# Optimization experiments

Hardware: AMD Instinct MI355X
Metric: run time of the kernel (lower is better)

Reference implementation:

```python
import math
import jax, jax.numpy as jnp
from jax import lax
import numpy as np

D_MODEL = 1024
BATCH = 8
SEQ = 4096
DEPTH = 2
DEC_BATCH = 8
DEC_SEQ = 64

CHUNK = 64
N_META = 16
EPS = 1e-6
F32 = jnp.float32

SSD_HEADS = 8
SSD_HEAD_DIM = 64
SSD_INNER = SSD_HEADS * SSD_HEAD_DIM
SSD_GROUPS = 2
SSD_STATE = 128
SSD_CONV = 4
SSD_CONV_DIM = SSD_INNER + 2 * SSD_GROUPS * SSD_STATE
SSD_IN = SSD_INNER + SSD_CONV_DIM + SSD_HEADS

RW_HEADS = 8
RW_HEAD_DIM = 64
RW_DIM = RW_HEADS * RW_HEAD_DIM
RW_DECAY_LORA = 64
RW_A_LORA = 64
RW_GATE_LORA = 128
RW_IN = 3 * RW_DIM + RW_DECAY_LORA + RW_A_LORA + RW_GATE_LORA
RW_GN_EPS = 64e-5

HG_HEADS = 4
HG_KEY = 128
HG_VAL = 128
HG_KDIM = HG_HEADS * HG_KEY
HG_VDIM = HG_HEADS * HG_VAL
HG_IN = 2 * HG_KDIM + 2 * HG_VDIM

D_MIX = SSD_INNER + RW_DIM + HG_VDIM
N_IN = SSD_IN + RW_IN + HG_IN
D_FF = -(-8 * D_MODEL // (3 * 256)) * 256
EXP_CLAMP = 60.0


def _split(a, sizes):
    return jnp.split(a, np.cumsum(sizes)[:-1].tolist(), axis=-1)


def _rmsnorm(x, w):
    xf = x.astype(F32)
    y = xf * lax.rsqrt(jnp.mean(jnp.square(xf), -1, keepdims=True) + EPS)
    return (y * w.astype(F32)).astype(x.dtype)


def _group_rmsnorm(x, w, n_groups):
    shp = x.shape
    xf = x.astype(F32).reshape(shp[:-1] + (n_groups, shp[-1] // n_groups))
    y = xf * lax.rsqrt(jnp.mean(jnp.square(xf), -1, keepdims=True) + EPS)
    return y.reshape(shp) * w.astype(F32)


def _group_layernorm(x, w, b, n_groups, eps):
    shp = x.shape
    xf = x.astype(F32).reshape(shp[:-1] + (n_groups, shp[-1] // n_groups))
    mu = jnp.mean(xf, -1, keepdims=True)
    var = jnp.mean(jnp.square(xf - mu), -1, keepdims=True)
    y = (xf - mu) * lax.rsqrt(var + eps)
    return y.reshape(shp) * w.astype(F32) + b.astype(F32)


def _masked_exp(diff, mask):
    return jnp.where(mask, jnp.exp(jnp.where(mask, diff, 0.0)), 0.0)


def _causal_conv(u, buf, w, b):
    up = jnp.concatenate([buf.astype(u.dtype), u], axis=1)
    T = u.shape[1]
    y = sum(up[:, j:j + T] * w[j] for j in range(SSD_CONV)) + b
    return jax.nn.silu(y), up[:, -(SSD_CONV - 1):]


def _token_shift(u, prev, mu):
    shifted = jnp.concatenate([prev[:, None].astype(u.dtype), u[:, :-1]], axis=1)
    return u + (shifted - u) * mu, u[:, -1]


def _ssd_chunk_scan(x, loga, Bm, Cm, h0, chunk):
    b, T = x.shape[:2]
    n = T // chunk
    R = SSD_HEADS // SSD_GROUPS
    mask = jnp.tril(jnp.ones((chunk, chunk), bool))[None, :, :, None, None]

    def blocks(a):
        return jnp.moveaxis(a.astype(F32).reshape((b, n, chunk) + a.shape[2:]), 1, 0)

    def step(h, inp):
        xc, ac, bc, cc = inp
        xg = xc.reshape(b, chunk, SSD_GROUPS, R, SSD_HEAD_DIM)
        cum = jnp.cumsum(ac, axis=1).reshape(b, chunk, SSD_GROUPS, R)
        L = _masked_exp(cum[:, :, None] - cum[:, None], mask)
        cb = jnp.einsum('bign,bjgn->bijg', cc, bc)
        y = jnp.einsum('bijgr,bjgrp->bigrp', L * cb[..., None], xg)
        y = y + jnp.einsum('bign,bgrpn->bigrp', cc, h) * jnp.exp(cum)[..., None]
        h = h * jnp.exp(cum[:, -1])[..., None, None] + jnp.einsum(
            'bjgrp,bjgn->bgrpn', xg * jnp.exp(cum[:, -1:] - cum)[..., None], bc)
        return h, y

    hg0 = h0.astype(F32).reshape(b, SSD_GROUPS, R, SSD_HEAD_DIM, SSD_STATE)
    hT, ys = lax.scan(step, hg0, (blocks(x), blocks(loga), blocks(Bm), blocks(Cm)))
    y = jnp.moveaxis(ys, 0, 1).reshape(b, T, SSD_HEADS, SSD_HEAD_DIM)
    return y, hT.reshape(b, SSD_HEADS, SSD_HEAD_DIM, SSD_STATE)


def _gla_chunk_scan(q, k, v, logf, S0, chunk):
    b, T, H, K = q.shape
    n = T // chunk
    mask = jnp.tril(jnp.ones((chunk, chunk), bool))[None, :, :, None, None]

    def blocks(a):
        return jnp.moveaxis(a.astype(F32).reshape((b, n, chunk) + a.shape[2:]), 1, 0)

    def step(S, inp):
        qc, kc, vc, fc = inp
        cum = jnp.cumsum(fc, axis=1)
        dec = _masked_exp(cum[:, :, None] - cum[:, None], mask)
        A = jnp.einsum('bijhk,bjhk->bijh', dec * qc[:, :, None], kc)
        o = jnp.einsum('bijh,bjhv->bihv', A, vc) + jnp.einsum('bihk,bhkv->bihv', qc * jnp.exp(cum), S)
        S = S * jnp.exp(cum[:, -1])[..., None] + jnp.einsum(
            'bjhk,bjhv->bhkv', kc * jnp.exp(cum[:, -1:] - cum), vc)
        return S, o

    ST, os_ = lax.scan(step, S0.astype(F32), tuple(blocks(a) for a in (q, k, v, logf)))
    return jnp.moveaxis(os_, 0, 1).reshape(b, T, H, v.shape[-1]), ST


def _rwkv7_scan(r, w, k, v, a, bb, S0):
    def step(S, inp):
        rt, wt, kt, vt, at, bt = inp
        sa = jnp.einsum('bhvk,bhk->bhv', S, at)
        S = S * wt[:, :, None, :] + sa[..., None] * bt[:, :, None, :] + vt[..., None] * kt[:, :, None, :]
        return S, jnp.einsum('bhvk,bhk->bhv', S, rt)

    xs = tuple(jnp.moveaxis(t.astype(F32), 1, 0) for t in (r, w, k, v, a, bb))
    ST, outs = lax.scan(step, S0.astype(F32), xs)
    return jnp.moveaxis(outs, 0, 1), ST


def _run_segments(scan_fn, arrays, state, segs):
    outs, start = [], 0
    for length, chunk in segs:
        y, state = scan_fn(*[a[:, start:start + length] for a in arrays], state, chunk)
        outs.append(y)
        start += length
    return jnp.concatenate(outs, axis=1), state


def _lower_bounds(logits):
    s = jax.nn.softmax(logits.astype(F32), axis=0)
    return jnp.cumsum(s, axis=0) - s[0]


def _mixer(h, l, ssm0, conv0, rw0, shift0, hg0, segs, p):
    b, T, _ = h.shape
    proj = jnp.einsum('btd,dn->btn', h, p['w_in'][l])
    z, xbc, dt_raw, rw_in, hg_in = _split(proj, [SSD_INNER, SSD_CONV_DIM, SSD_HEADS, RW_IN, HG_IN])

    xbc, conv_new = _causal_conv(xbc, conv0, p['conv_w'][l], p['conv_b'][l])
    xs, Bm, Cm = _split(xbc.astype(F32), [SSD_INNER, SSD_GROUPS * SSD_STATE, SSD_GROUPS * SSD_STATE])
    dt = jax.nn.softplus(dt_raw.astype(F32) + p['dt_bias'][l])
    loga = -jnp.exp(p['a_log'][l].astype(F32)) * dt
    xh = xs.reshape(b, T, SSD_HEADS, SSD_HEAD_DIM)
    y_ssd, ssm_new = _run_segments(
        _ssd_chunk_scan,
        (xh * dt[..., None], loga, Bm.reshape(b, T, SSD_GROUPS, SSD_STATE), Cm.reshape(b, T, SSD_GROUPS, SSD_STATE)),
        ssm0, segs)
    y_ssd = (y_ssd + p['d_skip'][l][:, None] * xh).reshape(b, T, SSD_INNER)
    y_ssd = _group_rmsnorm(y_ssd * jax.nn.silu(z.astype(F32)), p['ssd_norm_w'][l], SSD_GROUPS)

    rw_in, shift_new = _token_shift(rw_in, shift0, p['rw_mu'][l])
    r, k, v, xw, xa, xg = _split(rw_in.astype(F32), [RW_DIM] * 3 + [RW_DECAY_LORA, RW_A_LORA, RW_GATE_LORA])
    logw = -jax.nn.softplus(-(p['rw_w0'][l] + jnp.tanh(xw) @ p['rw_w2'][l])) - 0.5
    decay = jnp.exp(-jnp.exp(logw))
    a = jax.nn.sigmoid(p['rw_a0'][l] + xa @ p['rw_a2'][l])
    g = jax.nn.sigmoid(xg) @ p['rw_g2'][l]
    heads = lambda t: t.reshape(b, T, RW_HEADS, RW_HEAD_DIM)
    kk = heads(k * p['rw_kk'][l])
    kk = kk * lax.rsqrt(jnp.sum(kk * kk, -1, keepdims=True) + 1e-12)
    k = k * (1.0 + (a - 1.0) * p['rw_ka'][l])
    rh, kh, vh, ah = heads(r), heads(k), heads(v), heads(a)
    o_rw, rw_new = _rwkv7_scan(rh, heads(decay), kh, vh, -kk, kk * ah, rw0)
    o_rw = _group_layernorm(o_rw.reshape(b, T, RW_DIM), p['rw_lnx_w'][l], p['rw_lnx_b'][l], RW_HEADS, RW_GN_EPS)
    bonus = jnp.sum(rh * kh * p['rw_rk'][l].reshape(RW_HEADS, RW_HEAD_DIM), -1, keepdims=True) * vh
    y_rw = (o_rw + bonus.reshape(b, T, RW_DIM)) * g

    q, fz, inp, gg = _split(hg_in.astype(F32), [HG_KDIM, HG_KDIM, HG_VDIM, HG_VDIM])
    lb = _lower_bounds(p['hg_lb_logits'])[l]
    logf = jax.nn.log_sigmoid(fz) + jnp.log1p(lb * jnp.exp(jnp.minimum(-fz, EXP_CLAMP)))
    kg = (1.0 - lb) * jax.nn.sigmoid(-fz)
    hk = lambda t: t.reshape(b, T, HG_HEADS, HG_KEY)
    o_hg, hg_new = _run_segments(
        _gla_chunk_scan, (hk(q), hk(kg), inp.reshape(b, T, HG_HEADS, HG_VAL), hk(logf)), hg0, segs)
    y_hg = _group_rmsnorm(o_hg.reshape(b, T, HG_VDIM), p['hg_norm_w'][l], HG_HEADS) * jax.nn.silu(gg)

    y = jnp.concatenate([y_ssd, y_rw, y_hg], axis=-1).astype(h.dtype)
    out = jnp.einsum('btm,md->btd', y, p['w_out'][l])
    dt_ = h.dtype
    return out, (ssm_new.astype(dt_), conv_new.astype(dt_), rw_new.astype(dt_),
                 shift_new.astype(dt_), hg_new.astype(dt_))


def _swiglu(h, wg, wu, wd):
    return (jax.nn.silu(h @ wg) * (h @ wu)) @ wd


def _trunk(x, states, segs, p):
    new = [[] for _ in range(5)]
    for l in range(DEPTH):
        st = [s[l] for s in states]
        m, ns = _mixer(_rmsnorm(x, p['norm1_w'][l]), l, *st, segs, p)
        x = x + m
        x = x + _swiglu(_rmsnorm(x, p['norm2_w'][l]), p['w_gate'][l], p['w_up'][l], p['w_down'][l])
        for lst, s in zip(new, ns):
            lst.append(s)
    return _rmsnorm(x, p['final_norm_w']), [jnp.stack(lst) for lst in new]


def setup_inputs(seed: int = 0) -> dict:
    k = jax.random.split(jax.random.key(seed), 40)

    def nrm(i, shape, scale):
        return jax.random.normal(k[i], shape, jnp.float32) * scale

    L = DEPTH
    dt0 = jnp.exp(jax.random.uniform(k[12], (L, SSD_HEADS), jnp.float32, math.log(1e-3), math.log(1e-1)))
    return {
        'x_prompt': nrm(0, (BATCH, SEQ, D_MODEL), 1.0),
        'x_sample': nrm(1, (DEC_BATCH, DEC_SEQ, D_MODEL), 1.0),
        'state_ssm': nrm(2, (L, DEC_BATCH, SSD_HEADS, SSD_HEAD_DIM, SSD_STATE), 0.1),
        'state_conv': nrm(3, (L, DEC_BATCH, SSD_CONV - 1, SSD_CONV_DIM), 1.0),
        'state_rwkv': nrm(4, (L, DEC_BATCH, RW_HEADS, RW_HEAD_DIM, RW_HEAD_DIM), 0.1),
        'state_shift': nrm(5, (L, DEC_BATCH, RW_IN), 1.0),
# ... rest of the reference not shown
```

## Files before the change

kernel.hip:

```cpp
#include <hip/hip_runtime.h>
#include <hip/hip_bf16.h>
#include <hip/hip_cooperative_groups.h>
#include <cstdio>
namespace cg = cooperative_groups;

#ifndef MEGA
#define MEGA 1
#endif

typedef unsigned short u16;
using bf16x8 = __attribute__((ext_vector_type(8))) short;
using f32x16 = __attribute__((ext_vector_type(16))) float;
using f32x4v = __attribute__((ext_vector_type(4))) float;

constexpr int DM = 1024;
constexpr int M_TOT = 33408;
constexpr int M_PROMPT = 32896;
constexpr int T_P = 4112;
constexpr int LDP = 5376;
constexpr int N_IN = 5384;
constexpr int D_FF = 2816;
constexpr int NBLK16 = M_TOT / 16;
constexpr int C_Z = 0, C_R = 512, C_GG = 1024, C_XBC = 1536, C_K = 2560, C_V = 3072, C_XW = 3584, C_XA = 3648,
              C_XG = 3712, C_Q = 3840, C_F = 4352, C_I = 4864;
constexpr long O_YP = 0, O_YS = 33554432, O_PSSM = 34078720, O_PCONV = 35127296, O_PRWKV = 35176448,
               O_PSHIFT = 35700736, O_PHGRN = 35729408, O_SSSM = 36777984, O_SCONV = 37826560,
               O_SRWKV = 37875712, O_SSHIFT = 38400000, O_SHGRN = 38428672;

constexpr long OFF_W1T = 0, OFF_WOT = 5505024, OFF_WGU = 7077888, OFF_WDT = 12845056, OFF_W2T = 15728640, OFF_A2T = 15761408, OFF_G2T = 15794176, WB_TOTAL = 15859712;
constexpr long FOFF_RS = 0, FOFF_DTRAW = 33408, FOFF_RKS = 300672, FB_TOTAL = 567936;
struct Params {
  const float *x_prompt, *x_sample, *state_ssm, *state_conv, *state_rwkv, *state_shift, *state_hgrn, *meta,
      *norm1_w, *w_in, *conv_w, *conv_b, *dt_bias, *a_log, *d_skip, *ssd_norm_w, *rw_mu, *rw_w0, *rw_w2, *rw_a0,
      *rw_a2, *rw_g2, *rw_kk, *rw_ka, *rw_rk, *rw_lnx_w, *rw_lnx_b, *hg_lb, *hg_norm_w, *w_out, *norm2_w, *w_gate,
      *w_up, *w_down, *final_w;
  float* out;
  u16 *XB, *PROJ, *WB, *BND, *BND2, *ORW, *RWX;
  float *FB;
  unsigned* bar;
};

typedef __bf16 bf16x2_t __attribute__((ext_vector_type(2)));
typedef float f32x2_t __attribute__((ext_vector_type(2)));
__device__ __forceinline__ unsigned cvt2bf(float a, float b) {
  f32x2_t v = {a, b};
  bf16x2_t r = __builtin_convertvector(v, bf16x2_t);
  return __builtin_bit_cast(unsigned, r);
}
__device__ __forceinline__ u16 f2bf(float f) { return (u16)(cvt2bf(f, f) & 0xffffu); }
__device__ __forceinline__ float bf2f(u16 h) { return __uint_as_float(((unsigned)h) << 16); }
__device__ __forceinline__ float frcp_(float x) { return __builtin_amdgcn_rcpf(x); }
__device__ __forceinline__ float sigmoidf_(float x) { return frcp_(1.f + __expf(-x)); }
__device__ __forceinline__ float siluf_(float x) { return x * frcp_(1.f + __expf(-x)); }
// ... 187 lines not shown
      const int tid = opaque_tid();
#pragma unroll 4
      for (int i = 0; i < 16; ++i) {
        int e = v * 4096 + i * 256 + tid;
        if (e < 32768) {
          int n = e >> 6, k = e & 63;
          (p.WB + OFF_W2T)[e] = f2bf(p.rw_w2[(long)l * 64 * 512 + k * 512 + n]);
        } else if (e < 65536) {
          int e2 = e - 32768, n = e2 >> 6, k = e2 & 63;
          (p.WB + OFF_A2T)[e2] = f2bf(p.rw_a2[(long)l * 64 * 512 + k * 512 + n]);
        } else {
          int e2 = e - 65536, n = e2 >> 7, k = e2 & 127;
          (p.WB + OFF_G2T)[e2] = f2bf(p.rw_g2[(long)l * 128 * 512 + k * 512 + n]);
        }
      }
    } else {
      int v = u - CV_W1 - CV_WO - CV_WGU;
      int kt = v % 44, nt = v / 44;
      conv_tile<false>(p.w_down + (long)l * D_FF * DM, DM, nt * 64, nullptr, (p.WB + OFF_WDT), D_FF, kt * 64, nt * 64, smem);
    }
  }
}

template <bool WITH_DT>
__device__ __forceinline__ void phase_rowstat(const Params& p, int l, float* smem) {
  const int tid = opaque_tid(), lane = tid & 63, wid = tid >> 6;
  float* dtw = smem;
  if (WITH_DT) {
    __syncthreads();
    const float* w = p.w_in + (long)l * DM * N_IN + 1536;
    const float* nw = p.norm1_w + l * DM;
    for (int i = tid; i < 8192; i += 256) {
      int k = i >> 3, h = i & 7;
      dtw[i] = w[(long)k * N_IN + h] * nw[k];
    }
    __syncthreads();
  }
  for (int blk = BID, nb_ = NBLK; blk < NBLK16; blk += nb_) {
    for (int rr = wid; rr < 16; rr += 4) {
      int m = blk * 16 + rr;
      float ss = 0.f;
      float d[8];
#pragma unroll
      for (int h = 0; h < 8; ++h) d[h] = 0.f;
#pragma unroll 1
      for (int j = 0; j < 4; ++j) {
        int k0 = lane * 4 + 256 * j;
        uint2 raw = *(const uint2*)(p.XB + xb_off(m, k0));
        float xs[4] = {bf2f((u16)(raw.x & 0xffff)), bf2f((u16)(raw.x >> 16)), bf2f((u16)(raw.y & 0xffff)),
                       bf2f((u16)(raw.y >> 16))};
#pragma unroll
        for (int e = 0; e < 4; ++e) {
          float x = xs[e];
          ss += x * x;
          if (WITH_DT) {
            float4 w0 = *(const float4*)(dtw + (k0 + e) * 8);
            float4 w1 = *(const float4*)(dtw + (k0 + e) * 8 + 4);
            d[0] += x * w0.x; d[1] += x * w0.y; d[2] += x * w0.z; d[3] += x * w0.w;
            d[4] += x * w1.x; d[5] += x * w1.y; d[6] += x * w1.z; d[7] += x * w1.w;
          }
        }
      }
      ss = sum64(ss);
      float rs = rsqrtf(ss * (1.f / 1024.f) + 1e-6f);
      if (WITH_DT) {
#pragma unroll
        for (int h = 0; h < 8; ++h) d[h] = sum64(d[h]);
        if (lane == 0) {
#pragma unroll
          for (int h = 0; h < 8; ++h) (p.FB + FOFF_DTRAW)[(long)m * 8 + h] = d[h] * rs;
        }
      }
      if (lane == 0) (p.FB + FOFF_RS)[m] = rs;
    }
  }
}

constexpr int G_BK = 32, G_LDS_ROW = 80;
constexpr int G_OPER_BYTES = 128 * G_LDS_ROW;
template <int MODE, bool A_TILED>
__device__ __forceinline__ void phase_gemm(const Params& p, const u16* __restrict__ A, int lda, const u16* __restrict__ Bt, int K,
                           int nN, char* smem) {
  const int tid = opaque_tid(), lane = tid & 63, wid = tid >> 6, wm = wid >> 1, wn = wid & 1;
  const int nM = M_TOT / 128;
  const int ntiles = nM * nN;
  const int nk = K / G_BK;
  const int lrow = tid >> 2, lkc = tid & 3;
  for (int tile = BID, nb_ = NBLK; tile < ntiles; tile += nb_) {
    constexpr int GM = 32;
    int grp = tile / (GM * nN);
    int first_m = grp * GM;
    int gsz = min(GM, nM - first_m);
    int rem = tile - grp * GM * nN;
    int pm = first_m + rem % gsz, pn = rem / gsz;
    const u16* gA = A_TILED ? A + (long)pm * (K >> 5) * 4096 + lrow * 32 + lkc * 8
                            : A + (long)(pm * 128 + lrow) * lda + lkc * 8;
    const u16* gB = Bt + (long)pn * (K >> 5) * 4096 + lrow * 32 + lkc * 8;
    f32x16 acc[2][2];
#pragma unroll
    for (int i = 0; i < 2; ++i)
#pragma unroll
      for (int j = 0; j < 2; ++j)
#pragma unroll
// ... 66 lines not shown
#undef G_LOAD
#undef G_STORE
#undef G_READ
#undef G_MMA
    int te = tid;
    asm volatile("" : "+v"(te));
    const int lane_e = te & 63, wm_e = te >> 7, wn_e = (te >> 6) & 1;
    const int lr0 = wm_e * 64 + 4 * (lane_e >> 5);
    const int lc0 = wn_e * 64 + (lane_e & 31);
    if (MODE == 1) {
      u16* ST = (u16*)smem;
#pragma unroll
      for (int i = 0; i < 2; ++i)
#pragma unroll
        for (int r = 0; r < 16; ++r) {
          const int lr = lr0 + i * 32 + (r & 3) + 8 * (r >> 2);
          const float rs = (p.FB + FOFF_RS)[pm * 128 + lr];
#pragma unroll
          for (int j = 0; j < 2; ++j) ST[lr * 136 + lc0 + j * 32] = f2bf(acc[i][j][r] * rs);
        }
      __syncthreads();
      const int col0 = pn * 128;
      const int bnd_j = (col0 >= C_R && col0 < C_GG) ? (col0 - C_R) : ((col0 >= C_K && col0 < C_Q) ? (col0 - C_K + 512) : -1);
      const bool bc = (col0 >= C_XBC + 512 && col0 < C_XBC + 1024);
#pragma unroll
      for (int q = 0; q < 8; ++q) {
        const int c = te + 256 * q, crow = c >> 4, cc = (c & 15) * 8;
        const uint4 v = *(const uint4*)(ST + crow * 136 + cc);
        const int row = pm * 128 + crow;
        *(uint4*)(p.PROJ + (long)row * LDP + col0 + cc) = v;
        if (bnd_j >= 0 && (crow & 15) == 15) *(uint4*)(p.BND + (long)(row >> 4) * 1792 + bnd_j + cc) = v;
        if (bc && (crow & 15) >= 13)
          *(uint4*)(p.BND2 + ((long)(row >> 4) * 3 + ((crow & 15) - 13)) * 512 + (col0 - (C_XBC + 512)) + cc) = v;
      }
    } else if (MODE == 2) {
      float* SF = (float*)smem;
#pragma unroll
      for (int i = 0; i < 2; ++i) {
        if (i) __syncthreads();
#pragma unroll
        for (int r = 0; r < 16; ++r) {
          const int l2 = wm_e * 32 + (r & 3) + 8 * (r >> 2) + 4 * (lane_e >> 5);
#pragma unroll
          for (int j = 0; j < 2; ++j) SF[l2 * 132 + lc0 + j * 32] = acc[i][j][r];
        }
        __syncthreads();
#pragma unroll
        for (int q = 0; q < 4; ++q) {
          const int c = te + 256 * q, l2 = c >> 4, cc = (c & 15) * 8;
          const int row = pm * 128 + (l2 >> 5) * 64 + i * 32 + (l2 & 31);
          float d[8], x[8];
          ld8(SF + l2 * 132 + cc, d);
          u16* px = p.XB + xb_off(row, pn * 128 + cc);
          unpack8(*(const uint4*)px, x);
#pragma unroll
          for (int e = 0; e < 8; ++e) x[e] += d[e];
          *(uint4*)px = pack8(x);
        }
      }
    } else {
      u16* ST = (u16*)smem;
      u16* ACT = p.PROJ;
#pragma unroll
      for (int i = 0; i < 2; ++i)
#pragma unroll
        for (int r = 0; r < 16; ++r) {
          const int lr = lr0 + i * 32 + (r & 3) + 8 * (r >> 2);
          const float rs = (p.FB + FOFF_RS)[pm * 128 + lr];
          const float g = acc[i][0][r] * rs, u = acc[i][1][r] * rs;
          ST[lr * 72 + wn_e * 32 + (lane_e & 31)] = f2bf(siluf_(g) * u);
        }
      __syncthreads();
#pragma unroll
      for (int q = 0; q < 4; ++q) {
        const int c = te + 256 * q, crow = c >> 3, cc = (c & 7) * 8;
        const uint4 v = *(const uint4*)(ST + crow * 72 + cc);
        *(uint4*)(ACT + wtile_off(pm * 128 + crow, pn * 64 + cc, D_FF)) = v;
      }
    }
  }
}

__device__ __forceinline__ void phase_pre(const Params& p, int l, float* smem) {
  u16* XWb = (u16*)smem;
  u16* XAb = (u16*)smem + 16 * 72;
  constexpr int LDW = 260;
  float* AW = smem + 1152;
  float* AA = smem + 1152 + 16 * LDW;
  const float* mu = p.rw_mu + l * 1792;
  for (int blk = BID, nb_ = NBLK; blk < NBLK16; blk += nb_) {
    const int tid = opaque_tid(), lane = tid & 63, wid = tid >> 6;
// ... 105 lines not shown
#pragma unroll
        for (int e = 0; e < 8; ++e) {
          kk[e] = kt[e] * kkw[e];
          ssq += kk[e] * kk[e];
          kp[e] = kt[e] * (1.f + (aa[e] - 1.f) * kaw[e]);
          rks += rt[e] * kp[e] * rkw[e];
        }
        ssq = sum8(ssq);
        rks = sum8(rks);
        const float rn = rsqrtf(ssq + 1e-12f);
        *(uint4*)(row + C_K + ch0) = pack8(kp);
#pragma unroll
        for (int e = 0; e < 8; ++e) kk[e] *= rn;
        *(uint4*)(p.RWX + m * 1536 + 512 + ch0) = pack8(kk);
#pragma unroll
        for (int e = 0; e < 8; ++e) kk[e] *= aa[e];
        *(uint4*)(p.RWX + m * 1536 + 1024 + ch0) = pack8(kk);
        if ((Q & 7) == 0) (p.FB + FOFF_RKS)[m * 8 + head] = rks;
      }
      __syncthreads();
    }
    {
      u16* CB = (u16*)(smem + 1152);
      const u16* b2row = p.BND2 + (long)(blk > 0 ? blk - 1 : 0) * 1536;
      const float* scrow = p.state_conv + ((long)l * 8 + (s >= 8 ? s - 8 : 0)) * 3072 + 512;
#pragma unroll 1
      for (int j = 0; j < 4; ++j) {
        const int cc0 = j * 128 + Q * 8;
        const float* cw = p.conv_w + (long)l * 4096 + 512 + cc0;
        float acc[8];
        ld8(p.conv_b + l * 1024 + 512 + cc0, acc);
#pragma unroll
        for (int d = 0; d < 4; ++d) {
          const int tr = T - 3 + d;
          const int trn = tr < 0 ? 3 + tr : 0;
          float u[8], w[8];
          const u16* src = (tr >= 0) ? (row + (long)(d - 3) * LDP + C_XBC + 512 + cc0) : (b2row + trn * 512 + cc0);
          unpack8(*(const uint4*)src, u);
          if (first && tr < 0) {
            if (s >= 8) ld8(scrow + trn * 1024 + cc0, u);
            else {
#pragma unroll
              for (int e = 0; e < 8; ++e) u[e] = 0.f;
            }
          }
          ld8(cw + d * 1024, w);
#pragma unroll
          for (int e = 0; e < 8; ++e) acc[e] += w[e] * u[e];
        }
#pragma unroll
        for (int e = 0; e < 8; ++e) acc[e] = siluf_(acc[e]);
        *(uint4*)(CB + T * 512 + cc0) = pack8(acc);
      }
      __syncthreads();
#pragma unroll
      for (int j = 0; j < 4; ++j)
        *(uint4*)(row + C_XBC + 512 + j * 128 + Q * 8) = *(const uint4*)(CB + T * 512 + j * 128 + Q * 8);
    }
#undef SHIFT8
    if (t0 + 16 == seq_len(s)) {
      float* o = p.out + (s < 8 ? O_PSHIFT + ((long)l * 8 + s) * 1792 : O_SSHIFT + ((long)l * 8 + (s - 8)) * 1792);
      for (int j = tid; j < 1792; j += 256) o[j] = bf2f(p.BND[(long)blk * 1792 + j]);
    }
  }
}

__device__ __forceinline__ void scan_rwkv(const Params& p, int l, int s, int h, int q, float* smem) {
  const int tid = opaque_tid(), lane = tid & 63, wid = tid >> 6;
  float* R_ = smem;
  float* W_ = smem + 1024;
  float* K_ = smem + 2048;
  float* A_ = smem + 3072;
  float* B_ = smem + 4096;
  float* V_ = smem + 5120;
  float* O_ = smem + 5376;
  const int rl = wid * 4 + (lane >> 4);
  const int row = q * 16 + rl;
  const int ksl = (lane & 15) * 4;
  const int base = seq_base(s), T = seq_len(s);
  float s0 = 0.f, s1 = 0.f, s2 = 0.f, s3 = 0.f;
  if (s >= 8) {
    const float* st = p.state_rwkv + (((long)l * 8 + (s - 8)) * 8 + h) * 4096 + row * 64 + ksl;
    float4 v = *(const float4*)st;
    s0 = v.x; s1 = v.y; s2 = v.z; s3 = v.w;
  }
// ... 220 lines not shown
  const int tid = opaque_tid(), lane = tid & 63, wid = tid >> 6;
  float* B_ = smem;
  float* C_ = smem + 2048;
  float* X_ = smem + 4096;
  float* O_ = smem + 4352;
  float* DT_ = smem + 5200;
  float* DE_ = smem + 5216;
  const int rl = wid * 4 + (lane >> 4);
  const int row = q * 16 + rl;
  const int ksl4 = (lane & 15) * 4;
  const int g = h >> 2;
  const int base = seq_base(s), T = seq_len(s);
  float st[8];
#pragma unroll
  for (int i = 0; i < 8; ++i) st[i] = 0.f;
  if (s >= 8) {
    const float* sp = p.state_ssm + (((long)l * 8 + (s - 8)) * 8 + h) * 8192 + row * 128 + ksl4;
    float4 a = *(const float4*)sp, b = *(const float4*)(sp + 64);
    st[0] = a.x; st[1] = a.y; st[2] = a.z; st[3] = a.w; st[4] = b.x; st[5] = b.y; st[6] = b.z; st[7] = b.w;
  }
  const float* cw = p.conv_w + (long)l * 4 * 1024;
  const int skq8 = (tid & 15) * 8;
  const int xc_x = h * 64 + q * 16 + (tid & 15);
  const float cx0 = cw[xc_x], cx1 = cw[1024 + xc_x], cx2 = cw[2048 + xc_x], cx3 = cw[3072 + xc_x];
  const float cxb = p.conv_b[l * 1024 + xc_x];
  const float dtb = p.dt_bias[l * 8 + h];
  const float aexp = __expf(p.a_log[l * 8 + h]);
  const float dsk = p.d_skip[l * 8 + h];
  const int stt = tid >> 4;
  const int nblk = T / 16;
  uint4 rawb, rawc;
  float xr[4];
  float dtr = 0.f;
  u16 zc = 0, zn = 0;
#define SSD_LOAD(M0)                                                              \
  {                                                                               \
    {                                                                             \
      const u16* prow = p.PROJ + ((long)(M0) + stt) * LDP + C_XBC + g * 128 + skq8; \
      rawb = *(const uint4*)(prow + 512);                                         \
      rawc = *(const uint4*)(prow + 768);                                         \
    }                                                                             \
    {                                                                             \
      const long mr = (long)(M0) + stt;                                           \
      const u16* colx = p.PROJ + mr * LDP + C_XBC + xc_x;                         \
      _Pragma("unroll") for (int j = 0; j < 4; ++j) {                             \
        const long mm = mr - 3 + j;                                               \
        float vx;                                                                 \
        if (mm >= base) vx = bf2f(colx[(long)(j - 3) * LDP]);                     \
        else vx = (s >= 8) ? p.state_conv[((long)l * 8 + (s - 8)) * 3072 + (3 + (int)(mm - base)) * 1024 + xc_x] : 0.f; \
        xr[j] = vx;                                                               \
      }                                                                           \
    }                                                                             \
    if (tid < 16) dtr = (p.FB + FOFF_DTRAW)[((long)(M0) + tid) * 8 + h];                      \
    zn = p.PROJ[((long)(M0) + stt) * LDP + C_Z + h * 64 + q * 16 + (tid & 15)];   \
  }
  SSD_LOAD(base);
  __syncthreads();
  const bool wr = (lane & 15) == 0;
  const int ooff = wr ? rl : (512 + lane);
  const int ostr = wr ? 16 : 0;
  const bool wr4 = (lane & 15) < 4;
  const int ooff4 = wr4 ? (rl + (lane & 3) * 16) : (512 + lane);
  const int ostr4 = wr4 ? 16 : 0;
  u16 zp = 0;
  for (int blk = 0; blk < nblk; ++blk) {
    const long m0 = base + blk * 16;
    zp = zc;
    zc = zn;
    float* Oc = O_ + (blk & 1) * 256;
    {
      {
        const unsigned bw[4] = {rawb.x, rawb.y, rawb.z, rawb.w}, cwd[4] = {rawc.x, rawc.y, rawc.z, rawc.w};
        float bv[8], cv[8];
#pragma unroll
        for (int e = 0; e < 8; ++e) {
          bv[e] = bf2f((u16)((bw[e >> 1] >> ((e & 1) * 16)) & 0xffff));
          cv[e] = bf2f((u16)((cwd[e >> 1] >> ((e & 1) * 16)) & 0xffff));
        }
        *(float4*)(B_ + stt * 128 + skq8) = make_float4(bv[0], bv[1], bv[2], bv[3]);
        *(float4*)(B_ + stt * 128 + skq8 + 4) = make_float4(bv[4], bv[5], bv[6], bv[7]);
        *(float4*)(C_ + stt * 128 + skq8) = make_float4(cv[0], cv[1], cv[2], cv[3]);
        *(float4*)(C_ + stt * 128 + skq8 + 4) = make_float4(cv[4], cv[5], cv[6], cv[7]);
      }
      {
        float y = cx0 * xr[0] + cx1 * xr[1] + cx2 * xr[2] + cx3 * xr[3] + cxb;
        X_[stt * 16 + (tid & 15)] = siluf_(y);
      }
      if (tid < 16) {
        float dtv = softplusf_(dtr + dtb);
        DT_[tid] = dtv;
        DE_[tid] = __expf(-aexp * dtv);
      }
    }
    __syncthreads();
    if (blk > 0) {
      u16* pz = p.PROJ + (m0 - 16 + stt) * LDP + C_Z + h * 64 + q * 16 + (tid & 15);
      *pz = f2bf(O_[((blk - 1) & 1) * 256 + stt * 16 + (tid & 15)] * siluf_(bf2f(zp)));
    }
    if (blk + 1 < nblk) SSD_LOAD(m0 + 16);
    __builtin_amdgcn_sched_barrier(0);
    {
      float4 b0 = *(const float4*)(B_ + ksl4), b1 = *(const float4*)(B_ + 64 + ksl4);
      float4 c0 = *(const float4*)(C_ + ksl4), c1 = *(const float4*)(C_ + 64 + ksl4);
      float xv = X_[rl], dt = DT_[0], de = DE_[0];
      float yp4[4] = {0.f, 0.f, 0.f, 0.f};
      const float dsk16 = dsk * (1.f / 16.f);
#pragma unroll
      for (int tt = 0; tt < 16; ++tt) {
        float4 b0n, b1n, c0n, c1n;
        float xvn, dtn, den;
// ... 20 lines not shown
          const float r4 = reduce4x16(yp4[0], yp4[1], yp4[2], yp4[3], lane);
          Oc[ooff4 + (tt - 3) * ostr4] = r4;
        }
        __builtin_amdgcn_sched_barrier(0);
        if (tt + 1 < 16) { b0 = b0n; b1 = b1n; c0 = c0n; c1 = c1n; xv = xvn; dt = dtn; de = den; }
      }
    }
    __builtin_amdgcn_sched_barrier(0);
    __syncthreads();
  }
  {
    const long m0 = base + (nblk - 1) * 16;
    u16* pz = p.PROJ + (m0 + stt) * LDP + C_Z + h * 64 + q * 16 + (tid & 15);
    *pz = f2bf(O_[((nblk - 1) & 1) * 256 + stt * 16 + (tid & 15)] * siluf_(bf2f(zc)));
  }
  __syncthreads();
#undef SSD_LOAD
  {
    float* o = p.out + (s < 8 ? O_PSSM + (((long)l * 8 + s) * 8 + h) * 8192
                              : O_SSSM + (((long)l * 8 + (s - 8)) * 8 + h) * 8192);
    *(float4*)(o + row * 128 + ksl4) = make_float4(st[0], st[1], st[2], st[3]);
    *(float4*)(o + row * 128 + 64 + ksl4) = make_float4(st[4], st[5], st[6], st[7]);
  }
  if (h == 0 && q == 0) {
    float* o = p.out + (s < 8 ? O_PCONV + ((long)l * 8 + s) * 3072 : O_SCONV + ((long)l * 8 + (s - 8)) * 3072);
    const long lastblk = (long)(base + T) / 16 - 1;
    for (int i = tid; i < 3072; i += 256) {
      int r = i >> 10, c = i & 1023;
      o[i] = (c < 512) ? bf2f(p.PROJ[(long)(base + T - 3 + r) * LDP + C_XBC + c])
                       : bf2f(p.BND2[(lastblk * 3 + r) * 512 + (c - 512)]);
    }
  }
}

__device__ __forceinline__ void phase_scan(const Params& p, int l, float* smem) {
  for (int u = BID, nb_ = NBLK; u < 1536; u += nb_) {
    int sample = u >= 768;
    int v = sample ? u - 768 : u;
    int type = v % 3, w = v / 3;
    if (type == 0) {
      int q = w & 3, h = (w >> 2) & 7, b = w >> 5;
      scan_rwkv(p, l, b + 8 * sample, h, q, smem);
    } else if (type == 1) {
      int q = w & 7, h = (w >> 3) & 3, b = w >> 5;
      scan_hgrn(p, l, b + 8 * sample, h, q, smem);
    } else {
      int q = w & 3, h = (w >> 2) & 7, b = w >> 5;
      scan_ssd(p, l, b + 8 * sample, h, q, smem);
    }
  }
}

__device__ __forceinline__ void phase_post(const Params& p, int l, float* smem) {
  constexpr int LDG = 516;
  float* GA = smem;
  for (int blk = BID, nb_ = NBLK; blk < NBLK16; blk += nb_) {
    const int tid = opaque_tid(), lane = tid & 63, wid = tid >> 6;
    const int T = tid >> 4, Q = tid & 15;
    const long m0 = (long)blk * 16;
    const long m = m0 + T;
    __syncthreads();
    {
      bf16x8 ag[4];
      const u16* arow = p.PROJ + (m0 + (lane & 15)) * LDP + C_XG + (lane >> 4) * 8;
#pragma unroll
      for (int ks = 0; ks < 4; ++ks) ag[ks] = *(const bf16x8*)(arow + ks * 32);
#pragma unroll
      for (int nt = 0; nt < 8; ++nt) {
        const int n = (wid * 8 + nt) * 16 + (lane & 15);
        f32x4v acc = {0.f, 0.f, 0.f, 0.f};
#pragma unroll
        for (int ks = 0; ks < 4; ++ks) {
          bf16x8 bg = *(const bf16x8*)((p.WB + OFF_G2T) + n * 128 + ks * 32 + (lane >> 4) * 8);
          acc = __builtin_amdgcn_mfma_f32_16x16x32_bf16(ag[ks], bg, acc, 0, 0, 0);
        }
#pragma unroll
        for (int r = 0; r < 4; ++r) GA[((lane >> 4) * 4 + r) * LDG + n] = acc[r];
      }
    }
    __syncthreads();
    u16* row = p.PROJ + m * LDP;
#pragma unroll 1
    for (int g = 0; g < 2; ++g) {
// ... 66 lines not shown
      if (t < 16) continue;
      dst = p.out + O_YP + ((long)b * 4096 + (t - 16)) * DM;
    } else {
      dst = p.out + O_YS + (long)(m - M_PROMPT) * DM;
    }
    float x[16];
    float ss = 0.f;
#pragma unroll
    for (int j = 0; j < 2; ++j) {
      uint4 raw = *(const uint4*)(p.XB + xb_off(m, lane * 8 + 512 * j));
      unsigned wv[4] = {raw.x, raw.y, raw.z, raw.w};
#pragma unroll
      for (int e = 0; e < 8; ++e) {
        x[j * 8 + e] = bf2f((u16)((wv[e >> 1] >> ((e & 1) * 16)) & 0xffff));
        ss += x[j * 8 + e] * x[j * 8 + e];
      }
    }
    ss = sum64(ss);
    float rs = rsqrtf(ss * (1.f / 1024.f) + 1e-6f);
#pragma unroll
    for (int j = 0; j < 2; ++j) {
      int k0 = lane * 8 + 512 * j;
      float4 w0 = *(const float4*)(p.final_w + k0), w1 = *(const float4*)(p.final_w + k0 + 4);
      *(float4*)(dst + k0) = make_float4(x[j * 8 + 0] * rs * w0.x, x[j * 8 + 1] * rs * w0.y, x[j * 8 + 2] * rs * w0.z,
                                         x[j * 8 + 3] * rs * w0.w);
      *(float4*)(dst + k0 + 4) = make_float4(x[j * 8 + 4] * rs * w1.x, x[j * 8 + 5] * rs * w1.y,
                                             x[j * 8 + 6] * rs * w1.z, x[j * 8 + 7] * rs * w1.w);
    }
  }
}


#define XB_TMO      128
#define XB_XCNT(j)  (256  + 64 * (j))
#define XB_XSUB(j)  (1280 + 64 * (j))
#define XB_XGEN(j)  (2304 + 64 * (j))
#define XB_TOP      3328
#define XB_TOPGEN   3392
#define XCD_BAR_WORDS 3456
#define XB_SPIN_CAP (1u << 22)
__device__ __forceinline__ unsigned xb_ld(unsigned* p) { return __hip_atomic_load(p, __ATOMIC_RELAXED, __HIP_MEMORY_SCOPE_AGENT); }
__device__ __forceinline__ unsigned xb_add(unsigned* p, unsigned v) { return __hip_atomic_fetch_add(p, v, __ATOMIC_RELAXED, __HIP_MEMORY_SCOPE_AGENT); }
__device__ __forceinline__ unsigned xb_xcc_id() { return (unsigned)__builtin_amdgcn_s_getreg((3 << 11) | 20) & 0xFu; }
#define XB_SPIN(cond, bar) do { unsigned _sp = 0; while (cond) { __builtin_amdgcn_s_sleep(1); \
    if ((++_sp & 255u) == 0u) { if (xb_ld(&(bar)[XB_TMO])) break; if (_sp > XB_SPIN_CAP) { atomicAdd(&(bar)[XB_TMO], 1u); break; } } } } while (0)

__device__ __forceinline__ void xcd_barrier_post(unsigned* bar) {
  if (threadIdx.x == 0) (void)xb_add(&bar[XB_XCNT(xb_xcc_id())], 1u);
}
__device__ __forceinline__ void xcd_barrier_complete(unsigned* bar, unsigned x, unsigned& nloc, unsigned& nx) {
  const unsigned G = gridDim.x;
  unsigned sum, cnt, mine, sp = 0u;
  for (;;) {
    sum = 0u; cnt = 0u; mine = 0u;
#pragma unroll
    for (unsigned j = 0; j < 16; ++j) { const unsigned c = xb_ld(&bar[XB_XCNT(j)]); sum += c; cnt += (c > 0u) ? 1u : 0u; mine = (j == x) ? c : mine; }
    if (sum == G) break;
    __builtin_amdgcn_s_sleep(1);
    if ((++sp & 255u) == 0u) { if (xb_ld(&bar[XB_TMO])) break; if (sp > XB_SPIN_CAP) { atomicAdd(&bar[XB_TMO], 1u); break; } }
  }
  nloc = mine > 0u ? mine : 1u; nx = cnt > 0u ? cnt : 1u;
}
__device__ __forceinline__ void xcd_barrier(unsigned* bar, volatile unsigned* st) {
  asm volatile("s_waitcnt vmcnt(0)" ::: "memory");
  __syncthreads();
  if (threadIdx.x == 0) {
    __builtin_amdgcn_s_waitcnt(0);
// ... 13 lines not shown
      xb_add(&bar[XB_XGEN(x)], 1u);
      asm volatile("s_waitcnt vmcnt(0)" ::: "memory");
    } else {
      XB_SPIN(xb_ld(&bar[XB_XGEN(x)]) == gen, bar);
      __builtin_amdgcn_fence(__ATOMIC_ACQUIRE, "agent");
      asm volatile("s_waitcnt vmcnt(0)" ::: "memory");
    }
  }
  __syncthreads();
}

constexpr int SMEM_BYTES = 40960;
__device__ __forceinline__ void run_phase(const Params& p, int ph, char* smem) {
  if (ph == 0) { phase_embed(p); return; }
  if (ph == 19) { phase_final(p); return; }
  int l = (ph - 1) / 9, s = (ph - 1) % 9;
  float* fs = (float*)smem;
  switch (s) {
    case 0: phase_convert(p, l, fs); phase_rowstat<true>(p, l, fs); break;
    case 1: phase_gemm<1, true>(p, p.XB, DM, (p.WB + OFF_W1T), 1024, LDP / 128, smem); break;
    case 2: phase_pre(p, l, fs); break;
    case 3: phase_scan(p, l, fs); break;
    case 4: phase_post(p, l, fs); break;
    case 5: phase_gemm<2, false>(p, p.PROJ, LDP, (p.WB + OFF_WOT), 1536, 8, smem); break;
    case 6: phase_rowstat<false>(p, l, fs); break;
    case 7: phase_gemm<3, true>(p, p.XB, DM, (p.WB + OFF_WGU), 1024, 44, smem); break;
    case 8: phase_gemm<2, true>(p, p.PROJ, D_FF, (p.WB + OFF_WDT), D_FF, 8, smem); break;
  }
}
constexpr int N_PHASES = 20;

#if MEGA
__global__ void __launch_bounds__(256, 3) k_mega(Params p) {
  __shared__ __attribute__((aligned(16))) char smem[SMEM_BYTES];
  __shared__ uint4 xb_words;
  if (threadIdx.x == 0) { xb_words = make_uint4(0u, 0u, 0u, 0u); }
  __syncthreads();
  cg::grid_group grid = cg::this_grid();
  float* fs = (float*)smem;
  volatile unsigned* xst = (volatile unsigned*)&xb_words;
  xcd_barrier_post(p.bar);
  phase_embed(p);
  grid.sync();
#define GSYNC() do { unsigned* b_ = p.bar; asm volatile("" : "+s"(b_)); xcd_barrier(b_, xst); } while (0)
  {
    const int L0_ = 0;
    int l = opaque_s(L0_);
    phase_convert(p, l, fs);
    phase_rowstat<true>(p, l, fs);
    GSYNC();
    l = opaque_s(l);
    phase_gemm<1, true>(p, p.XB, DM, (p.WB + OFF_W1T), 1024, LDP / 128, smem);
    GSYNC();
    l = opaque_s(l);
    phase_pre(p, l, fs);
    GSYNC();
    l = opaque_s(l);
    phase_scan(p, l, fs);
    GSYNC();
    l = opaque_s(l);
    phase_post(p, l, fs);
    GSYNC();
    l = opaque_s(l);
    phase_gemm<2, false>(p, p.PROJ, LDP, (p.WB + OFF_WOT), 1536, 8, smem);
    GSYNC();
    l = opaque_s(l);
    phase_rowstat<false>(p, l, fs);
    GSYNC();
    l = opaque_s(l);
    phase_gemm<3, true>(p, p.XB, DM, (p.WB + OFF_WGU), 1024, 44, smem);
    GSYNC();
    l = opaque_s(l);
    phase_gemm<2, true>(p, p.PROJ, D_FF, (p.WB + OFF_WDT), D_FF, 8, smem);
    GSYNC();
  }
  {
    const int L0_ = 1;
    int l = opaque_s(L0_);
    phase_convert(p, l, fs);
    phase_rowstat<true>(p, l, fs);
    GSYNC();
    l = opaque_s(l);
    phase_gemm<1, true>(p, p.XB, DM, (p.WB + OFF_W1T), 1024, LDP / 128, smem);
    GSYNC();
    l = opaque_s(l);
    phase_pre(p, l, fs);
    GSYNC();
    l = opaque_s(l);
    phase_scan(p, l, fs);
    GSYNC();
    l = opaque_s(l);
    phase_post(p, l, fs);
    GSYNC();
    l = opaque_s(l);
    phase_gemm<2, false>(p, p.PROJ, LDP, (p.WB + OFF_WOT), 1536, 8, smem);
    GSYNC();
    l = opaque_s(l);
    phase_rowstat<false>(p, l, fs);
    GSYNC();
    l = opaque_s(l);
    phase_gemm<3, true>(p, p.XB, DM, (p.WB + OFF_WGU), 1024, 44, smem);
    GSYNC();
    l = opaque_s(l);
    phase_gemm<2, true>(p, p.PROJ, D_FF, (p.WB + OFF_WDT), D_FF, 8, smem);
    GSYNC();
  }
  phase_final(p);
}
#else
template <int PH>
__global__ void __launch_bounds__(256, 3) k_phase(Params p) {
  __shared__ __attribute__((aligned(16))) char smem[SMEM_BYTES];
  run_phase(p, PH, smem);
}
template <int PH>
static void launch_all(const Params& p, int grid, hipStream_t stream) {
  hipLaunchKernelGGL(k_phase<PH>, dim3(grid), dim3(256), 0, stream, p);
  if constexpr (PH + 1 < N_PHASES) launch_all<PH + 1>(p, grid, stream);
}
#endif

extern "C" void kernel_launch(void* const* d_in, const int* in_sizes, int n_in, void* d_out, int out_size, void* d_ws,
                              size_t ws_size, hipStream_t stream) {
  Params p{};
  const float** pf = (const float**)&p;
  for (int i = 0; i < 35; ++i) pf[i] = (const float*)d_in[i];
  p.out = (float*)d_out;
  char* ws = (char*)d_ws;
  size_t off = 0;
  auto take = [&](size_t bytes) { char* r = ws + off; off += (bytes + 255) & ~(size_t)255; return r; };
  p.XB = (u16*)take((size_t)M_TOT * DM * 2);
  p.PROJ = (u16*)take((size_t)M_TOT * LDP * 2);
  p.WB = (u16*)take((size_t)WB_TOTAL * 2);
  p.BND = (u16*)take((size_t)NBLK16 * 1792 * 2);
  p.BND2 = (u16*)take((size_t)NBLK16 * 3 * 512 * 2);
  p.ORW = (u16*)take((size_t)M_TOT * 512 * 2);
  p.FB = (float*)take((size_t)FB_TOTAL * 4);
  p.bar = (unsigned*)take((size_t)XCD_BAR_WORDS * 4);
  p.RWX = (u16*)d_out;
  if (off > ws_size) fprintf(stderr, "workspace too small: need %zu have %zu\n", off, ws_size);
#if MEGA
  static int grid_blocks = 0;
  if (!grid_blocks) {
    int dev = 0, cus = 0, per_cu = 0;
    hipGetDevice(&dev);
    hipDeviceGetAttribute(&cus, hipDeviceAttributeMultiprocessorCount, dev);
    hipOccupancyMaxActiveBlocksPerMultiprocessor(&per_cu, k_mega, 256, 0);
    if (per_cu > 3) per_cu = 3;
    grid_blocks = cus * per_cu;
  }
  hipMemsetAsync(p.bar, 0, (size_t)XCD_BAR_WORDS * 4, stream);
  void* args[] = {&p};
  hipError_t e = hipLaunchCooperativeKernel((void*)k_mega, dim3(grid_blocks), dim3(256), args, 0, stream);
  if (e != hipSuccess) fprintf(stderr, "cooperative launch failed: %s (grid %d)\n", hipGetErrorString(e), grid_blocks);
#else
  launch_all<0>(p, 768, stream);
#endif
}
// ... 1 lines not shown
```

Before: 6.540 ms.

## Fuse embed into rowstat, residual sumsq into out-proj GEMM, full conv in pre

```diff
diff --git a/kernel.hip b/kernel.hip
--- a/kernel.hip
+++ b/kernel.hip
@@ -28,7 +28,7 @@
                O_SRWKV = 37875712, O_SSHIFT = 38400000, O_SHGRN = 38428672;
 
 constexpr long OFF_W1T = 0, OFF_WOT = 5505024, OFF_WGU = 7077888, OFF_WDT = 12845056, OFF_W2T = 15728640, OFF_A2T = 15761408, OFF_G2T = 15794176, WB_TOTAL = 15859712;
-constexpr long FOFF_RS = 0, FOFF_DTRAW = 33408, FOFF_RKS = 300672, FB_TOTAL = 567936;
+constexpr long FOFF_RS = 0, FOFF_DTRAW = 33408, FOFF_RKS = 300672, FOFF_SS = 567936, FB_TOTAL = 601344;
 struct Params {
   const float *x_prompt, *x_sample, *state_ssm, *state_conv, *state_rwkv, *state_shift, *state_hgrn, *meta,
       *norm1_w, *w_in, *conv_w, *conv_b, *dt_bias, *a_log, *d_skip, *ssd_norm_w, *rw_mu, *rw_w0, *rw_w2, *rw_a0,
@@ -262,7 +262,7 @@
   }
 }
 
-template <bool WITH_DT>
+template <bool WITH_DT, bool EMB = false>
 __device__ __forceinline__ void phase_rowstat(const Params& p, int l, float* smem) {
   const int tid = opaque_tid(), lane = tid & 63, wid = tid >> 6;
   float* dtw = smem;
@@ -283,10 +283,27 @@
       float d[8];
 #pragma unroll
       for (int h = 0; h < 8; ++h) d[h] = 0.f;
+      const float* srow = nullptr;
+      if (EMB) {
+        if (m < M_PROMPT) {
+          int b = m / T_P, t = m - b * T_P;
+          srow = (t < 16) ? p.meta + (long)t * DM : p.x_prompt + ((long)b * 4096 + (t - 16)) * DM;
+        } else {
+          srow = p.x_sample + (long)(m - M_PROMPT) * DM;
+        }
+      }
 #pragma unroll 1
       for (int j = 0; j < 4; ++j) {
         int k0 = lane * 4 + 256 * j;
-        uint2 raw = *(const uint2*)(p.XB + xb_off(m, k0));
+        uint2 raw;
+        if (EMB) {
+          const float4 v = *(const float4*)(srow + k0);
+          raw.x = cvt2bf(v.x, v.y);
+          raw.y = cvt2bf(v.z, v.w);
+          *(uint2*)(p.XB + xb_off(m, k0)) = raw;
+        } else {
+          raw = *(const uint2*)(p.XB + xb_off(m, k0));
+        }
         float xs[4] = {bf2f((u16)(raw.x & 0xffff)), bf2f((u16)(raw.x >> 16)), bf2f((u16)(raw.y & 0xffff)),
                        bf2f((u16)(raw.y >> 16))};
 #pragma unroll
@@ -318,7 +335,7 @@
 
 constexpr int G_BK = 32, G_LDS_ROW = 80;
 constexpr int G_OPER_BYTES = 128 * G_LDS_ROW;
-template <int MODE, bool A_TILED>
+template <int MODE, bool A_TILED, bool ACC_SS = false>
 __device__ __forceinline__ void phase_gemm(const Params& p, const u16* __restrict__ A, int lda, const u16* __restrict__ Bt, int K,
                            int nN, char* smem) {
   const int tid = opaque_tid(), lane = tid & 63, wid = tid >> 6, wm = wid >> 1, wn = wid & 1;
@@ -431,7 +448,7 @@
       __syncthreads();
       const int col0 = pn * 128;
       const int bnd_j = (col0 >= C_R && col0 < C_GG) ? (col0 - C_R) : ((col0 >= C_K && col0 < C_Q) ? (col0 - C_K + 512) : -1);
-      const bool bc = (col0 >= C_XBC + 512 && col0 < C_XBC + 1024);
+      const bool bc = (col0 >= C_XBC && col0 < C_XBC + 1024);
 #pragma unroll
       for (int q = 0; q < 8; ++q) {
         const int c = te + 256 * q, crow = c >> 4, cc = (c & 15) * 8;
@@ -440,7 +457,7 @@
         *(uint4*)(p.PROJ + (long)row * LDP + col0 + cc) = v;
         if (bnd_j >= 0 && (crow & 15) == 15) *(uint4*)(p.BND + (long)(row >> 4) * 1792 + bnd_j + cc) = v;
         if (bc && (crow & 15) >= 13)
-          *(uint4*)(p.BND2 + ((long)(row >> 4) * 3 + ((crow & 15) - 13)) * 512 + (col0 - (C_XBC + 512)) + cc) = v;
+          *(uint4*)(p.BND2 + ((long)(row >> 4) * 3 + ((crow & 15) - 13)) * 1024 + (col0 - C_XBC) + cc) = v;
       }
     } else if (MODE == 2) {
       float* SF = (float*)smem;
@@ -464,7 +481,17 @@
           unpack8(*(const uint4*)px, x);
 #pragma unroll
           for (int e = 0; e < 8; ++e) x[e] += d[e];
-          *(uint4*)px = pack8(x);
+          const uint4 xp = pack8(x);
+          *(uint4*)px = xp;
+          if (ACC_SS) {
+            float xr[8];
+            unpack8(xp, xr);
+            float ss = 0.f;
+#pragma unroll
+            for (int e = 0; e < 8; ++e) ss += xr[e] * xr[e];
+            ss = sum16(ss);
+            if ((te & 15) == 0) atomicAdd((p.FB + FOFF_SS) + row, ss);
+          }
         }
       }
     } else {
@@ -475,7 +502,7 @@
 #pragma unroll
         for (int r = 0; r < 16; ++r) {
           const int lr = lr0 + i * 32 + (r & 3) + 8 * (r >> 2);
-          const float rs = (p.FB + FOFF_RS)[pm * 128 + lr];
+          const float rs = rsqrtf((p.FB + FOFF_SS)[pm * 128 + lr] * (1.f / 1024.f) + 1e-6f);
           const float g = acc[i][0][r] * rs, u = acc[i][1][r] * rs;
           ST[lr * 72 + wn_e * 32 + (lane_e & 31)] = f2bf(siluf_(g) * u);
         }
@@ -627,20 +654,20 @@
     }
     {
       u16* CB = (u16*)(smem + 1152);
-      const u16* b2row = p.BND2 + (long)(blk > 0 ? blk - 1 : 0) * 1536;
-      const float* scrow = p.state_conv + ((long)l * 8 + (s >= 8 ? s - 8 : 0)) * 3072 + 512;
+      const u16* b2row = p.BND2 + (long)(blk > 0 ? blk - 1 : 0) * 3072;
+      const float* scrow = p.state_conv + ((long)l * 8 + (s >= 8 ? s - 8 : 0)) * 3072;
 #pragma unroll 1
-      for (int j = 0; j < 4; ++j) {
+      for (int j = 0; j < 8; ++j) {
         const int cc0 = j * 128 + Q * 8;
-        const float* cw = p.conv_w + (long)l * 4096 + 512 + cc0;
+        const float* cw = p.conv_w + (long)l * 4096 + cc0;
         float acc[8];
-        ld8(p.conv_b + l * 1024 + 512 + cc0, acc);
+        ld8(p.conv_b + l * 1024 + cc0, acc);
 #pragma unroll
         for (int d = 0; d < 4; ++d) {
           const int tr = T - 3 + d;
           const int trn = tr < 0 ? 3 + tr : 0;
           float u[8], w[8];
-          const u16* src = (tr >= 0) ? (row + (long)(d - 3) * LDP + C_XBC + 512 + cc0) : (b2row + trn * 512 + cc0);
+          const u16* src = (tr >= 0) ? (row + (long)(d - 3) * LDP + C_XBC + cc0) : (b2row + trn * 1024 + cc0);
           unpack8(*(const uint4*)src, u);
           if (first && tr < 0) {
             if (s >= 8) ld8(scrow + trn * 1024 + cc0, u);
@@ -655,17 +682,19 @@
         }
 #pragma unroll
         for (int e = 0; e < 8; ++e) acc[e] = siluf_(acc[e]);
-        *(uint4*)(CB + T * 512 + cc0) = pack8(acc);
+        *(uint4*)(CB + T * 1024 + cc0) = pack8(acc);
       }
       __syncthreads();
 #pragma unroll
-      for (int j = 0; j < 4; ++j)
-        *(uint4*)(row + C_XBC + 512 + j * 128 + Q * 8) = *(const uint4*)(CB + T * 512 + j * 128 + Q * 8);
+      for (int j = 0; j < 8; ++j)
+        *(uint4*)(row + C_XBC + j * 128 + Q * 8) = *(const uint4*)(CB + T * 1024 + j * 128 + Q * 8);
     }
 #undef SHIFT8
     if (t0 + 16 == seq_len(s)) {
       float* o = p.out + (s < 8 ? O_PSHIFT + ((long)l * 8 + s) * 1792 : O_SSHIFT + ((long)l * 8 + (s - 8)) * 1792);
       for (int j = tid; j < 1792; j += 256) o[j] = bf2f(p.BND[(long)blk * 1792 + j]);
+      float* oc = p.out + (s < 8 ? O_PCONV + ((long)l * 8 + s) * 3072 : O_SCONV + ((long)l * 8 + (s - 8)) * 3072);
+      for (int i = tid; i < 3072; i += 256) oc[i] = bf2f(p.BND2[(long)blk * 3072 + i]);
     }
   }
 }
@@ -932,15 +961,13 @@
   const float* cw = p.conv_w + (long)l * 4 * 1024;
   const int skq8 = (tid & 15) * 8;
   const int xc_x = h * 64 + q * 16 + (tid & 15);
-  const float cx0 = cw[xc_x], cx1 = cw[1024 + xc_x], cx2 = cw[2048 + xc_x], cx3 = cw[3072 + xc_x];
-  const float cxb = p.conv_b[l * 1024 + xc_x];
   const float dtb = p.dt_bias[l * 8 + h];
   const float aexp = __expf(p.a_log[l * 8 + h]);
   const float dsk = p.d_skip[l * 8 + h];
   const int stt = tid >> 4;
   const int nblk = T / 16;
   uint4 rawb, rawc;
-  float xr[4];
+  u16 xraw = 0;
   float dtr = 0.f;
   u16 zc = 0, zn = 0;
 #define SSD_LOAD(M0)                                                              \
@@ -950,17 +977,7 @@
       rawb = *(const uint4*)(prow + 512);                                         \
       rawc = *(const uint4*)(prow + 768);                                         \
     }                                                                             \
-    {                                                                             \
-      const long mr = (long)(M0) + stt;                                           \
-      const u16* colx = p.PROJ + mr * LDP + C_XBC + xc_x;                         \
-      _Pragma("unroll") for (int j = 0; j < 4; ++j) {                             \
-        const long mm = mr - 3 + j;                                               \
-        float vx;                                                                 \
-        if (mm >= base) vx = bf2f(colx[(long)(j - 3) * LDP]);                     \
-        else vx = (s >= 8) ? p.state_conv[((long)l * 8 + (s - 8)) * 3072 + (3 + (int)(mm - base)) * 1024 + xc_x] : 0.f; \
-        xr[j] = vx;                                                               \
-      }                                                                           \
-    }                                                                             \
+    xraw = p.PROJ[((long)(M0) + stt) * LDP + C_XBC + xc_x];                     \
     if (tid < 16) dtr = (p.FB + FOFF_DTRAW)[((long)(M0) + tid) * 8 + h];                      \
     zn = p.PROJ[((long)(M0) + stt) * LDP + C_Z + h * 64 + q * 16 + (tid & 15)];   \
   }
@@ -992,10 +1009,7 @@
         *(float4*)(C_ + stt * 128 + skq8) = make_float4(cv[0], cv[1], cv[2], cv[3]);
         *(float4*)(C_ + stt * 128 + skq8 + 4) = make_float4(cv[4], cv[5], cv[6], cv[7]);
       }
-      {
-        float y = cx0 * xr[0] + cx1 * xr[1] + cx2 * xr[2] + cx3 * xr[3] + cxb;
-        X_[stt * 16 + (tid & 15)] = siluf_(y);
-      }
+      X_[stt * 16 + (tid & 15)] = bf2f(xraw);
       if (tid < 16) {
         float dtv = softplusf_(dtr + dtb);
         DT_[tid] = dtv;
@@ -1062,15 +1076,6 @@
     *(float4*)(o + row * 128 + ksl4) = make_float4(st[0], st[1], st[2], st[3]);
     *(float4*)(o + row * 128 + 64 + ksl4) = make_float4(st[4], st[5], st[6], st[7]);
   }
-  if (h == 0 && q == 0) {
-    float* o = p.out + (s < 8 ? O_PCONV + ((long)l * 8 + s) * 3072 : O_SCONV + ((long)l * 8 + (s - 8)) * 3072);
-    const long lastblk = (long)(base + T) / 16 - 1;
-    for (int i = tid; i < 3072; i += 256) {
-      int r = i >> 10, c = i & 1023;
-      o[i] = (c < 512) ? bf2f(p.PROJ[(long)(base + T - 3 + r) * LDP + C_XBC + c])
-                       : bf2f(p.BND2[(lastblk * 3 + r) * 512 + (c - 512)]);
-    }
-  }
 }
 
 __device__ __forceinline__ void phase_scan(const Params& p, int l, float* smem) {
@@ -1099,6 +1104,7 @@
     const int T = tid >> 4, Q = tid & 15;
     const long m0 = (long)blk * 16;
     const long m = m0 + T;
+    if (tid < 16) (p.FB + FOFF_SS)[m0 + tid] = 0.f;
     __syncthreads();
     {
       bf16x8 ag[4];
@@ -1211,10 +1217,11 @@
     for (int j = 0; j < 2; ++j) {
       int k0 = lane * 8 + 512 * j;
       float4 w0 = *(const float4*)(p.final_w + k0), w1 = *(const float4*)(p.final_w + k0 + 4);
-      *(float4*)(dst + k0) = make_float4(x[j * 8 + 0] * rs * w0.x, x[j * 8 + 1] * rs * w0.y, x[j * 8 + 2] * rs * w0.z,
-                                         x[j * 8 + 3] * rs * w0.w);
-      *(float4*)(dst + k0 + 4) = make_float4(x[j * 8 + 4] * rs * w1.x, x[j * 8 + 5] * rs * w1.y,
-                                             x[j * 8 + 6] * rs * w1.z, x[j * 8 + 7] * rs * w1.w);
+      typedef float f4nt __attribute__((ext_vector_type(4)));
+      f4nt o0 = {x[j * 8 + 0] * rs * w0.x, x[j * 8 + 1] * rs * w0.y, x[j * 8 + 2] * rs * w0.z, x[j * 8 + 3] * rs * w0.w};
+      f4nt o1 = {x[j * 8 + 4] * rs * w1.x, x[j * 8 + 5] * rs * w1.y, x[j * 8 + 6] * rs * w1.z, x[j * 8 + 7] * rs * w1.w};
+      __builtin_nontemporal_store(o0, (f4nt*)(dst + k0));
+      __builtin_nontemporal_store(o1, (f4nt*)(dst + k0 + 4));
     }
   }
 }
@@ -1231,7 +1238,7 @@
 __device__ __forceinline__ unsigned xb_ld(unsigned* p) { return __hip_atomic_load(p, __ATOMIC_RELAXED, __HIP_MEMORY_SCOPE_AGENT); }
 __device__ __forceinline__ unsigned xb_add(unsigned* p, unsigned v) { return __hip_atomic_fetch_add(p, v, __ATOMIC_RELAXED, __HIP_MEMORY_SCOPE_AGENT); }
 __device__ __forceinline__ unsigned xb_xcc_id() { return (unsigned)__builtin_amdgcn_s_getreg((3 << 11) | 20) & 0xFu; }
-#define XB_SPIN(cond, bar) do { unsigned _sp = 0; while (cond) { __builtin_amdgcn_s_sleep(1); \
+#define XB_SPIN(cond, bar) do { unsigned _sp = 0; while (cond) { __builtin_amdgcn_s_sleep(8); \
     if ((++_sp & 255u) == 0u) { if (xb_ld(&(bar)[XB_TMO])) break; if (_sp > XB_SPIN_CAP) { atomicAdd(&(bar)[XB_TMO], 1u); break; } } } } while (0)
 
 __device__ __forceinline__ void xcd_barrier_post(unsigned* bar) {
@@ -1291,8 +1298,8 @@
     case 2: phase_pre(p, l, fs); break;
     case 3: phase_scan(p, l, fs); break;
     case 4: phase_post(p, l, fs); break;
-    case 5: phase_gemm<2, false>(p, p.PROJ, LDP, (p.WB + OFF_WOT), 1536, 8, smem); break;
-    case 6: phase_rowstat<false>(p, l, fs); break;
+    case 5: phase_gemm<2, false, true>(p, p.PROJ, LDP, (p.WB + OFF_WOT), 1536, 8, smem); break;
+    case 6: break;
     case 7: phase_gemm<3, true>(p, p.XB, DM, (p.WB + OFF_WGU), 1024, 44, smem); break;
     case 8: phase_gemm<2, true>(p, p.PROJ, D_FF, (p.WB + OFF_WDT), D_FF, 8, smem); break;
   }
@@ -1309,15 +1316,13 @@
   float* fs = (float*)smem;
   volatile unsigned* xst = (volatile unsigned*)&xb_words;
   xcd_barrier_post(p.bar);
-  phase_embed(p);
-  grid.sync();
 #define GSYNC() do { unsigned* b_ = p.bar; asm volatile("" : "+s"(b_)); xcd_barrier(b_, xst); } while (0)
   {
     const int L0_ = 0;
     int l = opaque_s(L0_);
     phase_convert(p, l, fs);
-    phase_rowstat<true>(p, l, fs);
-    GSYNC();
+    phase_rowstat<true, true>(p, l, fs);
+    grid.sync();
     l = opaque_s(l);
     phase_gemm<1, true>(p, p.XB, DM, (p.WB + OFF_W1T), 1024, LDP / 128, smem);
     GSYNC();
@@ -1331,10 +1336,7 @@
     phase_post(p, l, fs);
     GSYNC();
     l = opaque_s(l);
-    phase_gemm<2, false>(p, p.PROJ, LDP, (p.WB + OFF_WOT), 1536, 8, smem);
-    GSYNC();
-    l = opaque_s(l);
-    phase_rowstat<false>(p, l, fs);
+    phase_gemm<2, false, true>(p, p.PROJ, LDP, (p.WB + OFF_WOT), 1536, 8, smem);
     GSYNC();
     l = opaque_s(l);
     phase_gemm<3, true>(p, p.XB, DM, (p.WB + OFF_WGU), 1024, 44, smem);
@@ -1362,10 +1364,7 @@
     phase_post(p, l, fs);
     GSYNC();
     l = opaque_s(l);
-    phase_gemm<2, false>(p, p.PROJ, LDP, (p.WB + OFF_WOT), 1536, 8, smem);
-    GSYNC();
-    l = opaque_s(l);
-    phase_rowstat<false>(p, l, fs);
+    phase_gemm<2, false, true>(p, p.PROJ, LDP, (p.WB + OFF_WOT), 1536, 8, smem);
     GSYNC();
     l = opaque_s(l);
     phase_gemm<3, true>(p, p.XB, DM, (p.WB + OFF_WGU), 1024, 44, smem);
@@ -1402,7 +1401,7 @@
   p.PROJ = (u16*)take((size_t)M_TOT * LDP * 2);
   p.WB = (u16*)take((size_t)WB_TOTAL * 2);
   p.BND = (u16*)take((size_t)NBLK16 * 1792 * 2);
-  p.BND2 = (u16*)take((size_t)NBLK16 * 3 * 512 * 2);
+  p.BND2 = (u16*)take((size_t)NBLK16 * 3 * 1024 * 2);
   p.ORW = (u16*)take((size_t)M_TOT * 512 * 2);
   p.FB = (float*)take((size_t)FB_TOTAL * 4);
   p.bar = (unsigned*)take((size_t)XCD_BAR_WORDS * 4);
```

Result: faster. 6.256 ms (-4.4%).
